# Optimization experiments

Measured on AMD Instinct MI355X. Metric: run time of the kernel, lower is better.

The kernel has to match this reference:

```python
"""Hybrid bidirectional encoder block with Hymba-style parallel head groups.

Input  x: (BATCH, SEQ, D_MODEL) float32.
Output   : (BATCH, SEQ, D_MODEL).

Per layer:
  h = RMSNorm(x); one combined input projection h @ w_in whose columns are split into
    group A (LongNet dilated sliding-window attention, 8 heads x 128) and
    group B (differential attention, 8 heads, q/k split into two 64-dim maps, v 128).
  Both groups use partial rotary (theta 500000) on the first quarter of each q/k head dim.
  Group A computes three (window, dilation) branches (128,1), (512,4), (2048,16) on
  stride-gathered keys (+-64 neighbours at distance multiples of the dilation) and merges
  them per position/head with weights proportional to their softmax denominators.
  Group B computes softmax(q1 k1) - lambda * softmax(q2 k2), weights v, per-head RMSNorm,
  scaled by (1 - lambda_init).
  Group outputs are concatenated and passed through one output projection; residual add.
  Then RMSNorm -> SwiGLU FFN -> residual add. One final RMSNorm.
"""
import math
import jax, jax.numpy as jnp
from jax import lax

D_MODEL = 2048
BATCH = 4
SEQ = 2048
DEPTH = 1

HEAD_DIM = 128
MIX_WIDTH = D_MODEL
A_HEADS = MIX_WIDTH // (2 * HEAD_DIM)
B_HEADS = MIX_WIDTH // (2 * HEAD_DIM)
A_WIDTH = A_HEADS * HEAD_DIM
B_WIDTH = B_HEADS * HEAD_DIM
DIFF_DIM = HEAD_DIM // 2
IN_WIDTH = 3 * A_WIDTH + 3 * B_WIDTH
DILATED_CONFIGS = ((128, 1), (512, 4), (2048, 16))
ROPE_THETA = 500000.0
ROPE_FRACTION = 4
D_FF = ((-(-8 * D_MODEL // 3) + 255) // 256) * 256
Q_BLOCK = 128
RMS_EPS = 1e-6
SUBLN_EPS = 1e-5
NEG_INF = -1e30


def rmsnorm(x, g, eps=RMS_EPS):
    xf = x.astype(jnp.float32)
    y = xf * lax.rsqrt(jnp.mean(xf * xf, axis=-1, keepdims=True) + eps)
    return (y * g.astype(jnp.float32)).astype(x.dtype)


def rope_tables(seq, rot_dim):
    inv_freq = ROPE_THETA ** (-jnp.arange(0, rot_dim, 2, dtype=jnp.float32) / rot_dim)
    ang = jnp.arange(seq, dtype=jnp.float32)[:, None] * inv_freq[None, :]
    return jnp.cos(ang), jnp.sin(ang)


def rope(x, cos, sin):
    r2 = cos.shape[-1]
    shape = (x.shape[1],) + (1,) * (x.ndim - 3) + (r2,)
    c, s = cos.reshape(shape), sin.reshape(shape)
    x1, x2 = x[..., :r2], x[..., r2:2 * r2]
    return jnp.concatenate([x1 * c - x2 * s, x2 * c + x1 * s, x[..., 2 * r2:]], axis=-1).astype(x.dtype)


def dilated_branch(q, k, v, dil, half):
    """Bidirectional dilated sliding window: query i attends to i + j*dil, |j| <= half.
    q,k,v: (B, S, H, Dh). Returns out (B, S, H, Dh) float32 and log-denominator (B, S, H)."""
    B, S, H, Dh = q.shape
    L = S // dil
    nb = -(-L // half)
    Lp = nb * half

    def by_residue(a):
        return a.reshape(B, L, dil, H, Dh).transpose(0, 2, 3, 1, 4)

    qs = jnp.pad(by_residue(q), ((0, 0), (0, 0), (0, 0), (0, Lp - L), (0, 0))).reshape(B, dil, H, nb, half, Dh)
    kpad = ((0, 0), (0, 0), (0, 0), (half, Lp - L + half), (0, 0))
    kp = jnp.pad(by_residue(k), kpad).reshape(B, dil, H, nb + 2, half, Dh)
    vp = jnp.pad(by_residue(v), kpad).reshape(B, dil, H, nb + 2, half, Dh)

    def band(a):
        return jnp.concatenate([a[:, :, :, :-2], a[:, :, :, 1:-1], a[:, :, :, 2:]], axis=4)

    kb, vb = band(kp), band(vp)
    s = jnp.einsum('brhnqe,brhnke->brhnqk', qs, kb, preferred_element_type=jnp.float32) * (Dh ** -0.5)
    blk = jnp.arange(nb)[:, None, None]
    qa = jnp.arange(half)[None, :, None]
    kj = jnp.arange(3 * half)[None, None, :]
    kpos = blk * half - half + kj
    dist = kj - half - qa
    mask = (jnp.abs(dist) <= half) & (kpos >= 0) & (kpos < L)
    s = jnp.where(mask, s, NEG_INF)
    m = jnp.max(s, axis=-1, keepdims=True)
    p = jnp.exp(s - m)
    den = jnp.sum(p, axis=-1)
    o = jnp.einsum('brhnqk,brhnke->brhnqe', p, vb.astype(jnp.float32)) / den[..., None]
    lse = m[..., 0] + jnp.log(den)
    o = o.reshape(B, dil, H, Lp, Dh)[:, :, :, :L].transpose(0, 3, 1, 2, 4).reshape(B, S, H, Dh)
    lse = lse.reshape(B, dil, H, Lp)[:, :, :, :L].transpose(0, 3, 1, 2).reshape(B, S, H)
    return o, lse


def dilated_attention(q, k, v):
    outs, lses = [], []
    for window, dil in DILATED_CONFIGS:
        o, lse = dilated_branch(q, k, v, dil, window // (2 * dil))
        outs.append(o)
        lses.append(lse)
    w = jax.nn.softmax(jnp.stack(lses, axis=0), axis=0)
    return jnp.einsum('gbsh,gbshe->bshe', w, jnp.stack(outs, axis=0))


def diff_attention(q, k, v, lam):
    """q,k: (B, S, H, 2, d); v: (B, S, H, 2d); dense bidirectional over 128-query blocks."""
    B, S, H, _, d = q.shape
    nqb = S // Q_BLOCK
    qb = q.reshape(B, nqb, Q_BLOCK, H, 2, d).transpose(1, 0, 3, 4, 2, 5)
    kt = k.transpose(0, 2, 3, 1, 4)
    vt = v.transpose(0, 2, 1, 3)

    def one_block(qblk):
        s = jnp.einsum('bhcqe,bhcke->bhcqk', qblk, kt, preferred_element_type=jnp.float32) * (d ** -0.5)
        p = jax.nn.softmax(s, axis=-1)
        a = p[:, :, 0] - lam * p[:, :, 1]
        return jnp.einsum('bhqk,bhke->bhqe', a, vt.astype(jnp.float32))

    o = lax.map(one_block, qb)
    return o.transpose(1, 0, 3, 2, 4).reshape(B, S, H, 2 * d)


def setup_inputs(seed: int = 0) -> dict:
    key = jax.random.key(seed)
    ks = jax.random.split(key, 11)
    f32 = jnp.float32

    def dense(k, shape):
        return jax.random.normal(k, shape, f32) * (shape[-2] ** -0.5)

    def gain(k, shape):
        return 1.0 + 0.02 * jax.random.normal(k, shape, f32)

    return {
        'x': jax.random.normal(ks[0], (BATCH, SEQ, D_MODEL), f32),
        'norm_attn': gain(ks[1], (DEPTH, D_MODEL)),
        'w_in': dense(ks[2], (DEPTH, D_MODEL, IN_WIDTH)),
        'lambda_qk': 0.1 * jax.random.normal(ks[3], (DEPTH, 4, DIFF_DIM), f32),
        'subln': gain(ks[4], (DEPTH, 2 * DIFF_DIM)),
        'w_out': dense(ks[5], (DEPTH, MIX_WIDTH, D_MODEL)),
        'norm_ffn': gain(ks[6], (DEPTH, D_MODEL)),
        'w_gate': dense(ks[7], (DEPTH, D_MODEL, D_FF)),
        'w_up': dense(ks[8], (DEPTH, D_MODEL, D_FF)),
        'w_down': dense(ks[9], (DEPTH, D_FF, D_MODEL)),
        'norm_final': gain(ks[10], (D_MODEL,)),
    }


def reference(x, norm_attn, w_in, lambda_qk, subln, w_out, norm_ffn, w_gate, w_up, w_down, norm_final):
    B, S, _ = x.shape
    cos_a, sin_a = rope_tables(S, HEAD_DIM // ROPE_FRACTION)
    cos_b, sin_b = rope_tables(S, DIFF_DIM // ROPE_FRACTION)
    splits = [A_WIDTH, 2 * A_WIDTH, 3 * A_WIDTH, 3 * A_WIDTH + B_WIDTH, 3 * A_WIDTH + 2 * B_WIDTH]
    for l in range(DEPTH):
        h = rmsnorm(x, norm_attn[l])
        proj = h @ w_in[l]
        qa, ka, va, qb, kb, vb = jnp.split(proj, splits, axis=-1)
        qa = rope(qa.reshape(B, S, A_HEADS, HEAD_DIM), cos_a, sin_a)
        ka = rope(ka.reshape(B, S, A_HEADS, HEAD_DIM), cos_a, sin_a)
        va = va.reshape(B, S, A_HEADS, HEAD_DIM)
        ya = dilated_attention(qa, ka, va).astype(x.dtype).reshape(B, S, A_WIDTH)
        lam_init = 0.8 - 0.6 * math.exp(-0.3 * l)
        lq = lambda_qk[l].astype(jnp.float32)
        lam = jnp.exp(jnp.sum(lq[0] * lq[1])) - jnp.exp(jnp.sum(lq[2] * lq[3])) + lam_init
        qb = rope(qb.reshape(B, S, B_HEADS, 2, DIFF_DIM), cos_b, sin_b)
        kb = rope(kb.reshape(B, S, B_HEADS, 2, DIFF_DIM), cos_b, sin_b)
        vb = vb.reshape(B, S, B_HEADS, 2 * DIFF_DIM)
        yb = diff_attention(qb, kb, vb, lam)
        yb = (rmsnorm(yb, subln[l], SUBLN_EPS) * (1.0 - lam_init)).astype(x.dtype).reshape(B, S, B_WIDTH)
        x = x + jnp.concatenate([ya, yb], axis=-1) @ w_out[l]
        h = rmsnorm(x, norm_ffn[l])
        x = x + (jax.nn.silu(h @ w_gate[l]) * (h @ w_up[l])) @ w_down[l]
    return rmsnorm(x, norm_final)
```

## Files before the change

kernel.hip:

```cpp
#include <hip/hip_runtime.h>
#include <hip/hip_cooperative_groups.h>
#include <hip/hip_bf16.h>
#include <cstdio>
#include <cstdint>
#include <cmath>
namespace cg = cooperative_groups;
__device__ __forceinline__ int mk_lane() { int l; asm volatile("v_mbcnt_lo_u32_b32 %0, -1, 0\n\tv_mbcnt_hi_u32_b32 %0, -1, %0" : "=v"(l)); return l & 63; }
namespace pg8 {
#define PG8_LAS __attribute__((address_space(3)))
typedef unsigned short bf16_t;
typedef short bf16x8 __attribute__((ext_vector_type(8)));
typedef float f32x4 __attribute__((ext_vector_type(4)));
typedef unsigned u32x4 __attribute__((ext_vector_type(4)));
constexpr int BM = 256, BK = 64, HALF = 128, HTB = HALF * BK * 2  , STAGE_BYTES = 8 * HTB, NXCD = 8, WGM = 8;

__host__ __device__ __forceinline__ int lds_byte(int r, int c) { const int st = (r >> 4) * 2 + (c >> 5), rr = r & 15, cc = c & 31, ob = rr * 64 + cc * 2; return st * 1024 + (ob ^ (((ob >> 9) & 1) << 5)); }
__host__ __device__ __forceinline__ void stage_rc(int b, int& R, int& C) { const int st = b / 1024, sb = b % 1024, swz = sb ^ (((sb >> 9) & 1) << 5); R = (st >> 1) * 16 + swz / 64; C = (st & 1) * 32 + (swz % 64) / 2; }
__host__ __device__ __forceinline__ int perm32(int rho) { const int n = rho >> 4, i = rho & 15; return 8 * (i >> 2) + 4 * n + (i & 3); }

struct Unit { int pm, pn, first, khalf, koff, nt, ul; };
struct Gemm { const bf16_t* A; const bf16_t* Bt; int M, N, K; };

struct StaticOrder {
    int nM, nN, nwg, G, c, dup, split_from, kh_bytes, kh_nt;
// ... 443 lines not shown
    od = __builtin_amdgcn_mfma_f32_32x32x16_bf16(pa2, PKV(l2, h2), od, 0, 0, 0);
    od = __builtin_amdgcn_mfma_f32_32x32x16_bf16(pa3, PKV(l3, h3), od, 0, 0, 0);
}
__device__ __forceinline__ void pv_d0(f32x16* o, int vb, bf16x8 pa0, bf16x8 pa1, bf16x8 pa2, bf16x8 pa3) {
    pv_one<0>(o[0], vb, pa0, pa1, pa2, pa3); pv_one<1>(o[1], vb, pa0, pa1, pa2, pa3); pv_one<2>(o[2], vb, pa0, pa1, pa2, pa3); pv_one<3>(o[3], vb, pa0, pa1, pa2, pa3);
}
template <int D0> __device__ __forceinline__ void pv_one32(f32x16& od, int vb, bf16x8 pa0, bf16x8 pa1) {
    const s16x4 l0 = tr_read<v_rd_off(D0, 0, 0)>(vb), h0 = tr_read<v_rd_off(D0, 0, 1)>(vb), l1 = tr_read<v_rd_off(D0, 1, 0)>(vb), h1 = tr_read<v_rd_off(D0, 1, 1)>(vb);
    asm volatile("s_waitcnt lgkmcnt(0)" ::: "memory"); SBAR();
    od = __builtin_amdgcn_mfma_f32_32x32x16_bf16(pa0, PKV(l0, h0), od, 0, 0, 0);
    od = __builtin_amdgcn_mfma_f32_32x32x16_bf16(pa1, PKV(l1, h1), od, 0, 0, 0);
}

typedef float f32x4c __attribute__((ext_vector_type(4)));
struct ConvJob {
    const float *w_gate, *w_up, *w_down, *w_out, *g_ffn; unsigned short *WGU, *WDN, *WOUT;
    int next, end, stride;
};
struct ConvItem { const float* W; unsigned short* dst; int N, K, k0, n0, drow; };
constexpr int CV_GU = 32 * 88, CV_DN = 88 * 32, CV_OUT = 32 * 32, CV_TOTAL = 2 * CV_GU + CV_DN + CV_OUT;
__device__ __forceinline__ ConvItem conv_item(const float* Jw_gate, const float* Jw_up, const float* Jw_down, const float* Jw_out, unsigned short* JWGU, unsigned short* JWDN, unsigned short* JWOUT, int q) {
    ConvItem it;
    const bool gu = q < 2 * CV_GU, dn = !gu && q < 2 * CV_GU + CV_DN; const int up = (q >= CV_GU) ? 1 : 0;
    const int rg = q - up * CV_GU, kbg = rg / 88, nbg = rg - kbg * 88;
    const int rd = gu ? 0 : (dn ? q - 2 * CV_GU : q - 2 * CV_GU - CV_DN), kbd = rd >> 5, nbd = rd & 31;
    it.W = gu ? (up ? Jw_up : Jw_gate) : (dn ? Jw_down : Jw_out);
    it.dst = gu ? JWGU : (dn ? JWDN : JWOUT);
    it.N = gu ? 5632 : 2048; it.K = dn ? 5632 : 2048;
    it.k0 = 64 * (gu ? kbg : kbd); it.n0 = 64 * (gu ? nbg : nbd);
    it.drow = gu ? 256 * (it.n0 >> 7) + 128 * up + (it.n0 & 127) : it.n0;
    return it;
}
__device__ __forceinline__ void attn_dense_body(const bf16* __restrict__ Qb, const bf16* __restrict__ Kh, const bf16* __restrict__ Vh,
                                                unsigned short* __restrict__ Ob, int ldo, int dbase, int seq, char* lds, const int wave_in, ConvJob& cj) {
    using S8 = SM<125000>;
    const int wid = wave_in, lane = mk_lane(), tid = wid * 64 + lane, r32 = lane & 31, hi = lane >> 5;
    bf16* V_lds = (bf16*)lds; bf16* K_lds = (bf16*)(lds + 2 * SHM_V);
    float* ws = (float*)(lds + 2 * SHM_V + 2 * SHM_K) + wid * 64; float* li_l = ws; float* al_l = ws + 32;
    float m_reg = -1e30f, l_reg = 0; f32x16 o[4] = {}; bf16x8 qr[4];
    const bf16* Qw = Qb + (long)(wid * QBLK + r32) * LDR + dbase * 16 + hi * 8;
#pragma unroll
    for (int d0 = 0; d0 < 4; ++d0) qr[d0] = *reinterpret_cast<const bf16x8*>(Qw + d0 * 16);
    const int sr = tid >> 4, sc = (tid & 15) * 8, vst0 = v_st(sr, sc), vst1 = v_st(32 + sr, sc);
    const int vb0 = (int)(uintptr_t)V_lds + v_rd_base(lane);
    struct { bf16x8 vs0, vs1, ks0; } sr_[2];
    const int krow = tid >> 3, kcol = dbase * 16 + (tid & 7) * 8, kst0 = KSWZ(krow, kcol * 2);
#define SLOAD(i, k0) do { sr_[i].vs0 = *reinterpret_cast<const bf16x8*>(&Vh[(long)((k0) + sr) * LDR + sc]); sr_[i].vs1 = *reinterpret_cast<const bf16x8*>(&Vh[(long)((k0) + 32 + sr) * LDR + sc]); \
    sr_[i].ks0 = *reinterpret_cast<const bf16x8*>(&Kh[(long)((k0) + krow) * LDR + kcol]); } while (0)
#define SWRITE(b, i) do { *(bf16x8*)((char*)V_lds + (b) * SHM_V + vst0) = sr_[i].vs0;          \
    *(bf16x8*)((char*)V_lds + (b) * SHM_V + vst1) = sr_[i].vs1;                              \
    *(bf16x8*)((char*)K_lds + (b) * SHM_K + kst0) = sr_[i].ks0; } while (0)
#define SWAIT() do {} while (0)
#define RESC(a) do { if (__any((a) < 1.f)) { if (hi == 0) al_l[r32] = (a); asm volatile("s_waitcnt lgkmcnt(0)" ::: "memory"); \
    _Pragma("unroll") for (int d = 0; d < 4; ++d) _Pragma("unroll") for (int r = 0; r < 16; ++r) o[d][r] *= al_l[crow(r, hi)]; } } while (0)
    f32x16 pA0, pA1, pB0, pB1; float mnA, mnB, alA, alB; bf16x8 pa0, pa1, pa2, pa3; const int NT = seq / KVBLK;
    const float* const jwg = cj.w_gate; const float* const jwu = cj.w_up; const float* const jwd = cj.w_down; const float* const jwo = cj.w_out;
    unsigned short* const jGU = cj.WGU; unsigned short* const jDN = cj.WDN; unsigned short* const jOUT = cj.WOUT; const int jnext = cj.next, jend = cj.end, jstride = cj.stride;
    float* cscr = (float*)(lds + SHM_ATTN); f32x4c cv0, cv1; int slot = 0;
#define CV_Q(k) (min(jnext + (k) * jstride, jend))
#define CV_LOAD(q) do { const ConvItem it_ = conv_item(jwg, jwu, jwd, jwo, jGU, jDN, jOUT, (q)); const float* s_ = it_.W + (size_t)(it_.k0 + (tid >> 3)) * it_.N + it_.n0 + 8 * (tid & 7); \
    cv0 = *(const f32x4c*)s_; cv1 = *(const f32x4c*)(s_ + 4); } while (0)
#define CV_WRITE() do { f32x4c* d_ = (f32x4c*)(cscr + (tid >> 3) * 64 + 8 * ((tid & 7) ^ ((tid >> 6) & 7))); d_[0] = cv0; d_[1] = cv1; } while (0)
#define CV_STORE(q) do { const ConvItem it_ = conv_item(jwg, jwu, jwd, jwo, jGU, jDN, jOUT, (q)); const int n_ = tid >> 3, c_ = tid & 7; const float* s_ = cscr + (8 * c_) * 64 + (n_ ^ (8 * c_)); \
    u32x4 o_; o_.x = cvtpk(s_[0], s_[64]); o_.y = cvtpk(s_[128], s_[192]); o_.z = cvtpk(s_[256], s_[320]); o_.w = cvtpk(s_[384], s_[448]); \
    *(u32x4*)(it_.dst + (size_t)(it_.drow + n_) * it_.K + it_.k0 + 8 * c_) = o_; } while (0)
#define CV_CONSUME() do { CV_WRITE(); const int qn_ = CV_Q(slot + 1); CV_LOAD(qn_); } while (0)
#define CV_FINISH() do { const int qc_ = CV_Q(slot); CV_STORE(qc_); ++slot; } while (0)
// ... 2 lines not shown
    SLOAD(SE, 0); asm volatile("s_waitcnt vmcnt(0)" ::: "memory"); SWRITE(0, SE); __syncthreads();
    qkt<4>(pA0, pA1, K_lds, qr, dbase, r32, hi); S8::partialSM(pA0, pA1, m_reg, mnA, alA);
    SLOAD(SO, KVBLK); if (2 < NT) SLOAD(SE, 2 * KVBLK);
    SWAIT(); SWRITE(1, SO); __syncthreads();
    for (int j = 1; j + 1 < NT; j += 2) {
        SBAR(); qkt<4>(pB0, pB1, (bf16*)((char*)K_lds + SHM_K), qr, dbase, r32, hi);
        finishSM(pA0, pA1, alA, l_reg, pa0, pa1, pa2, pa3); SBAR();
        SLOAD(SO, (j + 2) * KVBLK); SBAR();
        pv_d0(o, vb0, pa0, pa1, pa2, pa3); S8::partialSM(pB0, pB1, m_reg, mnB, alB);
        __syncthreads(); SWAIT(); SWRITE(0, SE);
        CV_CONSUME();
        RESC(alB); __syncthreads();
        CV_FINISH();
        SBAR(); qkt<4>(pA0, pA1, K_lds, qr, dbase, r32, hi);
        finishSM(pB0, pB1, alB, l_reg, pa0, pa1, pa2, pa3); SBAR();
        SLOAD(SE, min(j + 3, NT - 1) * KVBLK); SBAR();
        pv_d0(o, vb0 + (int)SHM_V, pa0, pa1, pa2, pa3); S8::partialSM(pA0, pA1, m_reg, mnA, alA);
        __syncthreads(); SWAIT(); SWRITE(1, SO);
        CV_CONSUME();
        RESC(alA); __syncthreads();
        CV_FINISH();
    }
    cj.next = min(jnext + slot * jstride, jend + jstride);
    SBAR(); qkt<4>(pB0, pB1, (bf16*)((char*)K_lds + SHM_K), qr, dbase, r32, hi);
    finishSM(pA0, pA1, alA, l_reg, pa0, pa1, pa2, pa3); SBAR();
    pv_d0(o, vb0, pa0, pa1, pa2, pa3); S8::partialSM(pB0, pB1, m_reg, mnB, alB);
    __syncthreads(); RESC(alB);
    finishSM(pB0, pB1, alB, l_reg, pa0, pa1, pa2, pa3); SBAR();
    pv_d0(o, vb0 + (int)SHM_V, pa0, pa1, pa2, pa3);
    if (hi == 0) li_l[r32] = l_reg; asm volatile("s_waitcnt lgkmcnt(0)" ::: "memory");
    float rli[16];
#pragma unroll
    for (int r = 0; r < 16; ++r) rli[r] = __builtin_amdgcn_rcpf(li_l[crow(r, hi)]);
    unsigned short* Ow = Ob + (long)(wid * QBLK) * ldo;
#pragma unroll
    for (int r = 0; r < 16; ++r) { int orow = crow(r, hi);
#pragma unroll
        for (int d0 = 0; d0 < 4; ++d0) Ow[(long)orow * ldo + d0 * 32 + r32] = f2bf1(o[d0][r] * rli[r]); }
#undef CV_LOAD
#undef CV_Q
#undef CV_STORE
#undef CV_WRITE
#undef CV_CONSUME
#undef CV_FINISH
#undef SLOAD
#undef SWRITE
#undef SWAIT
#undef RESC
}

__device__ __forceinline__ void swa_wave_unit(const bf16* __restrict__ base, long rstride, int qc, int kc, int vc, int t0, int L,
                                              unsigned short* __restrict__ Ob, long ostride, float* __restrict__ Lb, long lstride, char* lds_w, float* scr) {
    constexpr float SCALE = 0.088388347648318440f, C = SCALE * 1.4426950408889634f;
    const int lane = mk_lane(), r32 = lane & 31, hi = lane >> 5;
    bf16* K_lds = (bf16*)lds_w; char* V_lds = lds_w + 8192;
    bf16x8 qr[8];
    { const bf16* Qw = base + (long)(t0 + r32) * rstride + qc + hi * 8;
#pragma unroll
      for (int d0 = 0; d0 < 8; ++d0) qr[d0] = *reinterpret_cast<const bf16x8*>(Qw + d0 * 16); }
    const int srow = lane >> 4, scol = (lane & 15) * 8;
    const bf16* kbase = base + (long)srow * rstride + kc + scol; const bf16* vbase = base + (long)srow * rstride + vc + scol;
    bf16x8 st[2][8];
#define TILE_K0(i) (t0 - 64 + 32 * (i))
#define TILE_OK(i) (TILE_K0(i) >= 0 && TILE_K0(i) < L)
#define TILE_KC(i) (min(max(TILE_K0(i), 0), L - 32))
#define LD_TILE(buf, pbase, i) do { const bf16* p_ = (pbase) + (long)TILE_KC(i) * rstride; _Pragma("unroll") for (int j = 0; j < 8; ++j) st[buf][j] = *reinterpret_cast<const bf16x8*>(p_ + (long)(4 * j) * rstride); } while (0)
    f32x16 s[5];
    LD_TILE(0, kbase, 0);
#pragma unroll
    for (int i = 0; i < 5; ++i) {
        if (i < 4) LD_TILE((i + 1) & 1, kbase, i + 1); else LD_TILE((i + 1) & 1, vbase, 0);
// ... 25 lines not shown
    for (int i = 0; i < 5; ++i)
#pragma unroll
        for (int r = 0; r < 16; ++r) { s[i][r] = __builtin_amdgcn_exp2f(fmaf(s[i][r], C, mC)); l += s[i][r]; }
    { auto rr = __builtin_amdgcn_permlane32_swap(__float_as_uint(l), __float_as_uint(l), false, false);
      l = __uint_as_float(rr[0]) + __uint_as_float(rr[1]); }
    bf16x8 pa[5][2];
#pragma unroll
    for (int i = 0; i < 5; ++i) { PK4(s[i], 0, pa[i][0]); PK4(s[i], 8, pa[i][1]); }
    f32x16 o[4] = {};
    const int vb = (int)(uintptr_t)V_lds + v_rd_base(lane);
#pragma unroll
    for (int i = 0; i < 5; ++i) {
        if (i < 4) LD_TILE(i & 1, vbase, i + 1);
#pragma unroll
        for (int j = 0; j < 8; ++j) *(bf16x8*)(V_lds + v_st(4 * j + srow, scol)) = st[(i + 1) & 1][j];
        asm volatile("s_waitcnt lgkmcnt(0)" ::: "memory");
        pv_one32<0>(o[0], vb, pa[i][0], pa[i][1]); pv_one32<1>(o[1], vb, pa[i][0], pa[i][1]); pv_one32<2>(o[2], vb, pa[i][0], pa[i][1]); pv_one32<3>(o[3], vb, pa[i][0], pa[i][1]);
    }
#undef TILE_K0
#undef TILE_OK
#undef TILE_KC
#undef LD_TILE
    if (hi == 0) { scr[r32] = l; Lb[(long)(t0 + r32) * lstride] = m * SCALE + __logf(l); }
    asm volatile("s_waitcnt lgkmcnt(0)" ::: "memory");
    float rli[16];
#pragma unroll
    for (int r = 0; r < 16; ++r) rli[r] = __builtin_amdgcn_rcpf(scr[crow(r, hi)]);
#pragma unroll
    for (int r = 0; r < 16; ++r) { const long orow = (long)(t0 + crow(r, hi)) * ostride;
#pragma unroll
        for (int d0 = 0; d0 < 4; ++d0) Ob[orow + d0 * 32 + r32] = f2bf1(o[d0][r] * rli[r]); }
    asm volatile("s_waitcnt lgkmcnt(0)" ::: "memory");
}
__device__ __forceinline__ void swa_wg_unit(const bf16* __restrict__ QKVb, int gbr, int uidx, unsigned short* __restrict__ OAg, float* __restrict__ LSEg, char* lds, float* scr, const int wid) {
    constexpr float SCALE = 0.088388347648318440f, C = SCALE * 1.4426950408889634f;
    const int lane = mk_lane(), tid = wid * 64 + lane, r32 = lane & 31, hi = lane >> 5;
    const int dsh = 2 * gbr, dil = 1 << dsh, L = 2048 >> dsh, nblk = L >> 5; const bool big = nblk >= 8;
    const int upers = big ? (nblk >> 3) : 1; const int sub0 = big ? uidx / upers : 2 * uidx; const int qt0 = big ? (uidx % upers) * 8 : 0;
    const long rstride = (long)dil * LDR;
#define SUB_BASE(sub) (QKVb + ((size_t)((sub) >> (3 + dsh)) * 2048 + (((sub) >> 3) & (dil - 1))) * LDR + ((sub) & 7) * 128)
    const int srow = tid >> 4, scol = (tid & 15) * 8;
    bf16x8 kst[12], vst[12];
#pragma unroll
    for (int sl = 0; sl < 12; ++sl) {
        const int sub_s = big ? sub0 : sub0 + ((sl >> 2) & 1); const int kt_s = big ? min(max(qt0 - 2 + sl, 0), nblk - 1) : (sl & 3);
        const bf16* p_ = SUB_BASE(sub_s) + (long)(kt_s * 32 + srow) * rstride + scol;
        kst[sl] = *reinterpret_cast<const bf16x8*>(p_ + 1024);
    }
    const int sub_w = big ? sub0 : sub0 + (wid >> 2); const int qt = big ? qt0 + wid : (wid & 3); const int t0 = qt * 32;
    const bf16* base_w = SUB_BASE(sub_w);
    bf16x8 qr[8];
    { const bf16* Qw = base_w + (long)(t0 + r32) * rstride + hi * 8;
#pragma unroll
      for (int d0 = 0; d0 < 8; ++d0) qr[d0] = *reinterpret_cast<const bf16x8*>(Qw + d0 * 16); }
#pragma unroll
    for (int sl = 0; sl < 12; ++sl) *(bf16x8*)(lds + sl * 8192 + KSWZ(srow, scol * 2)) = kst[sl];
#pragma unroll
    for (int sl = 0; sl < 12; ++sl) {
        const int sub_s = big ? sub0 : sub0 + ((sl >> 2) & 1); const int kt_s = big ? min(max(qt0 - 2 + sl, 0), nblk - 1) : (sl & 3);
        const bf16* p_ = SUB_BASE(sub_s) + (long)(kt_s * 32 + srow) * rstride + scol;
        vst[sl] = *reinterpret_cast<const bf16x8*>(p_ + 2048);
    }
    __syncthreads();
    f32x16 s[5];
#pragma unroll
    for (int i = 0; i < 5; ++i) {
        const int kt = qt - 2 + i; const bool ok = kt >= 0 && kt < nblk;
        const int slot = big ? wid + i : 4 * (wid >> 2) + min(max(kt, 0), 3);
        const char* Ks = lds + slot * 8192;
        f32x16 p = f32x16{};
#pragma unroll
        for (int d0 = 0; d0 < 8; ++d0) { const int cb = (d0 * 16 + hi * 8) * 2;
            const bf16x8 b0 = *reinterpret_cast<const bf16x8*>(Ks + KSWZ(r32, cb));
            p = __builtin_amdgcn_mfma_f32_32x32x16_bf16(b0, qr[d0], p, 0, 0, 0); }
#pragma unroll
        for (int r = 0; r < 16; ++r) {
            bool keep = ok;
            if (i == 0) keep = keep && (crow(r, hi) >= r32);
            if (i == 4) keep = keep && (crow(r, hi) <= r32);
            s[i][r] = keep ? p[r] : -1e30f;
        }
    }
    float m = -1e30f;
#pragma unroll
    for (int i = 0; i < 5; ++i)
#pragma unroll
        for (int r = 0; r < 16; ++r) m = fmaxf(m, s[i][r]);
    { auto rr = __builtin_amdgcn_permlane32_swap(__float_as_uint(m), __float_as_uint(m), false, false);
      m = fmaxf(__uint_as_float(rr[0]), __uint_as_float(rr[1])); }
    const float mC = -m * C; float l = 0.f;
#pragma unroll
    for (int i = 0; i < 5; ++i)
// ... 15 lines not shown
        const int slot = big ? wid + i : 4 * (wid >> 2) + min(max(kt, 0), 3);
        const int vb = (int)(uintptr_t)(lds + slot * 8192) + v_rd_base(lane);
        pv_one32<0>(o[0], vb, pa[i][0], pa[i][1]); pv_one32<1>(o[1], vb, pa[i][0], pa[i][1]); pv_one32<2>(o[2], vb, pa[i][0], pa[i][1]); pv_one32<3>(o[3], vb, pa[i][0], pa[i][1]);
    }
    const size_t tok0 = ((size_t)(sub_w >> (3 + dsh)) * 2048 + ((sub_w >> 3) & (dil - 1))); const int hh = sub_w & 7;
    if (hi == 0) { scr[r32] = l; LSEg[(tok0 + (size_t)(t0 + r32) * dil) * 8 + hh] = m * SCALE + __logf(l); }
    asm volatile("s_waitcnt lgkmcnt(0)" ::: "memory");
    float rli[16];
#pragma unroll
    for (int r = 0; r < 16; ++r) rli[r] = __builtin_amdgcn_rcpf(scr[crow(r, hi)]);
#pragma unroll
    for (int r = 0; r < 16; ++r) { unsigned short* orow = OAg + (tok0 + (size_t)(t0 + crow(r, hi)) * dil) * 1024 + hh * 128;
#pragma unroll
        for (int d0 = 0; d0 < 4; ++d0) orow[d0 * 32 + r32] = f2bf1(o[d0][r] * rli[r]); }
    asm volatile("s_waitcnt lgkmcnt(0)" ::: "memory");
    __syncthreads();
#undef SUB_BASE
}
#undef SBAR
}
#ifndef MK_DUP_PHASE
#define MK_DUP_PHASE -1
#endif
#define NREP(k) (1 + (MK_DUP_PHASE == (k) ? 1 : 0))
#ifndef MK_ONE_LAUNCH
#define MK_ONE_LAUNCH 1
#endif
constexpr int NWAVES = 8;
constexpr int BATCH = 4, SEQ = 2048, DM = 2048, M = BATCH * SEQ, NIN = 6144, DFF = 5632, NGU = 2 * DFF, NHEAD = 8, HD = 128;
constexpr float RMS_EPS = 1e-6f, SUBLN_EPS = 1e-5f, LAM_INIT = 0.2f;
constexpr size_t MiB = 1u << 20;
constexpr size_t WS_SS1 = 0, WS_SS2 = 64 * 1024, WS_LSE = 1 * MiB;
constexpr size_t WS_QKV = 2 * MiB;
constexpr size_t WS_Y = 2 * MiB;
constexpr size_t WS_H = 34 * MiB;
constexpr size_t WS_WIN = 98 * MiB, WS_XN = 122 * MiB;
constexpr size_t WS_OA = 98 * MiB;
constexpr size_t WS_WOUT = 154 * MiB;
constexpr size_t WS_OB = 162 * MiB, WS_XG = 162 * MiB;
constexpr size_t WS_WGU = 194 * MiB, WS_WDN = 238 * MiB, WS_END = 260 * MiB;
static_assert(WS_H + (size_t)M * DFF * 2 <= WS_XG && WS_OA + (size_t)3 * M * 1024 * 2 <= WS_WOUT && WS_WDN + (size_t)DM * DFF * 2 <= WS_END && WS_WGU + (size_t)NGU * DM * 2 <= WS_WDN && WS_QKV + (size_t)M * NIN * 2 <= WS_WIN, "d_ws map");
constexpr int RING_BYTES = 131072, LDS_BYTES = 147456, MISC_OFF = 139264;
constexpr size_t WS_BAR = 128 * 1024, WS_CNT = 144 * 1024, WS_FLAG = 152 * 1024, BAR_BYTES = 32 * 1024;

#define GAS __attribute__((address_space(1)))
#define LAS __attribute__((address_space(3)))
typedef unsigned short bf16;
typedef unsigned v4u __attribute__((ext_vector_type(4)));
typedef float f32x4 __attribute__((ext_vector_type(4)));
#define LDS_WAIT() asm volatile("s_waitcnt lgkmcnt(0)" ::: "memory")
__device__ __forceinline__ unsigned f2bf(float f) { unsigned u = __builtin_bit_cast(unsigned, f); return (u + 0x7fffu + ((u >> 16) & 1u)) >> 16; }
__device__ __forceinline__ unsigned pk2(float lo, float hi) { return f2bf(lo) | (f2bf(hi) << 16); }
__device__ __forceinline__ float bflo(unsigned w) { return __uint_as_float(w << 16); }
__device__ __forceinline__ float bfhi(unsigned w) { return __uint_as_float(w & 0xffff0000u); }
__device__ __forceinline__ float wave_sum(float v) {
#pragma unroll
    for (int o = 1; o < 64; o <<= 1) v += __shfl_xor(v, o);
    return v;
}
__device__ __forceinline__ void transpose_item(const float* W, int K, int N, bf16* WT, int k0, int n0, int dst_row0, LAS float* scr, int lane, const float* ks = nullptr) {
    float wv[32];
#pragma unroll
    for (int i = 0; i < 32; ++i) { const int kk = 2 * i + (lane >> 5); wv[i] = W[(size_t)(k0 + kk) * N + n0 + (lane & 31)]; }
#pragma unroll
    for (int i = 0; i < 32; ++i) { const int kk = 2 * i + (lane >> 5); scr[kk * 33 + (lane & 31)] = wv[i]; }
    LDS_WAIT(); asm volatile("" ::: "memory");
    const int c = lane & 7;
    f32x4 g0 = {1.f, 1.f, 1.f, 1.f}, g1 = {1.f, 1.f, 1.f, 1.f};
    if (ks) { g0 = *(const f32x4*)(ks + k0 + 8 * c); g1 = *(const f32x4*)(ks + k0 + 8 * c + 4); }
#pragma unroll
    for (int j = 0; j < 4; ++j) { const int n = (lane >> 3) + 8 * j; const LAS float* s = scr + (8 * c) * 33 + n;
        v4u o; o.x = pk2(s[0 * 33] * g0.x, s[1 * 33] * g0.y); o.y = pk2(s[2 * 33] * g0.z, s[3 * 33] * g0.w); o.z = pk2(s[4 * 33] * g1.x, s[5 * 33] * g1.y); o.w = pk2(s[6 * 33] * g1.z, s[7 * 33] * g1.w);
        *(GAS v4u*)(WT + (size_t)(dst_row0 + n) * K + k0 + 8 * c) = o; }
    LDS_WAIT(); asm volatile("" ::: "memory");
}

// ... 90 lines not shown
    XcdBarrier bar; bar.bar = (unsigned*)(ws + WS_BAR); bar.x = 0; bar.st = nullptr;
    if (hi_ph - lo > 1) bar = xcd_barrier_post((unsigned*)(ws + WS_BAR), (volatile LAS unsigned*)(ldsl + MISC_OFF), wave);
    if (lo < -1000) cg::this_grid().sync();
#define SEAM(k) do { if (IN(k) && IN((k) + 1)) { for (int rb = 0; rb < (MK_DUP_PHASE == 30 ? 3 : 1); ++rb) xcd_barrier(bar, wave); } } while (0)

    if (IN(0)) for (int rep = 0; rep < NREP(0); ++rep) { const int lane = mk_lane(), tid = wave * 64 + lane;
        LAS float* scr = (LAS float*)(ldsl + wave * 16384);
        constexpr int I_IN = (DM / 64) * (NIN / 32), I_OUT = (DM / 64) * (DM / 32);
        for (int it = gw; it < I_IN; it += NGW) {
            if (it < I_IN) { const int nblk = NIN / 32, kb = it / nblk, nb = it % nblk; transpose_item(w_in, DM, NIN, WIN, 64 * kb, 32 * nb, 32 * nb, scr, lane); }
            else { const int r = it - I_IN; const int nblk = DM / 32, kb = r / nblk, nb = r % nblk; transpose_item(w_out, DM, DM, WOUT, 64 * kb, 32 * nb, 32 * nb, scr, lane); }
        }
        for (int m = gw; m < M; m += NGW) {
            const GAS f32x4* xr = (const GAS f32x4*)(x + (size_t)m * DM) + lane;
            f32x4 v[8]; float s = 0.f;
#pragma unroll
            for (int j = 0; j < 8; ++j) { v[j] = xr[64 * j]; s += (v[j].x * v[j].x + v[j].y * v[j].y) + (v[j].z * v[j].z + v[j].w * v[j].w); }
            const float rstd = 1.0f / sqrtf(wave_sum(s) * (1.f / DM) + RMS_EPS);
            GAS unsigned long long* o8 = (GAS unsigned long long*)(XN + (size_t)m * DM) + lane;
#pragma unroll
            for (int j = 0; j < 8; ++j) { const f32x4 gg = *((const GAS f32x4*)g_attn + lane + 64 * j);
                o8[64 * j] = (unsigned long long)pk2(v[j].x * rstd * gg.x, v[j].y * rstd * gg.y) | ((unsigned long long)pk2(v[j].z * rstd * gg.z, v[j].w * rstd * gg.w) << 32); }
        }
        for (int i = bx * (NWAVES * 64) + tid; i < M; i += G * NWAVES * 64) { SS1[i] = 0.f; SS2[i] = 0.f; }
    }
    SEAM(0);
    if (IN(1)) {
        pg8::Gemm g{XN, WIN, M, NIN, DM}; pg8::StaticOrder S; S.init(M, NIN, G, bx); S.dup = NREP(1);
        pg8::EpiQKV E{QKV, NIN};
        pg8::gemm_phase<pg8::EpiQKV, pg8::StaticOrder, true, true>(ldsl, g, S, E, wave);
    }
    SEAM(1);
    if (IN(2)) { const int lane = mk_lane();
        att::ConvJob cj{w_gate, w_up, w_down, w_out, g_ffn, WGU, WDN, WOUT, vcu, vcu + G * ((att::CV_TOTAL - 1 - vcu) / G), G};
        for (int uu = vcu; uu < BATCH * NHEAD * 2 * (SEQ / 256) * NREP(20); uu += G) { const int u = uu & 511;
            const int qb = u & 7, c = u >> 8, h = (u >> 3) & 7, b = (u >> 6) & 3;
            const att::bf16* rowb = (const att::bf16*)QKV + (size_t)b * SEQ * NIN;
            att::attn_dense_body(rowb + (size_t)qb * 256 * NIN + 3072 + h * HD, rowb + 4096 + h * HD, rowb + 5120 + h * HD,
                                 OB + (size_t)c * M * 1024 + ((size_t)b * SEQ + qb * 256) * 1024 + h * HD, 1024, 4 * c, SEQ, (char*)lds, wave, cj);
        }
        __syncthreads();
        {
            char* lds_w = (char*)lds + wave * 16384; float* scr = (float*)((char*)lds + RING_BYTES) + wave * 64;
            LAS float* tscr = (LAS float*)(ldsl + wave * 16384);
            constexpr int I_G = (DM / 64) * (DFF / 32), I_D = (DFF / 64) * (DM / 32);
#define CONV_ITEMS() do { for (int it = gw; it < 2 * I_G + I_D; it += NGW) { \
                if (it < 2 * I_G) { const int up = it >= I_G; const int r = it - up * I_G; const int nblk = DFF / 32, kb = r / nblk, nb = r % nblk, n0 = 32 * nb; \
                    transpose_item(up ? w_up : w_gate, DM, DFF, WGU, 64 * kb, n0, 256 * (n0 >> 7) + 128 * up + (n0 & 127), tscr, lane, g_ffn); } \
                else { const int r = it - 2 * I_G; const int nblk = DM / 32, kb = r / nblk, nb = r % nblk; transpose_item(w_down, DFF, DM, WDN, 64 * kb, 32 * nb, 32 * nb, tscr, lane); } } } while (0)
            for (int uu = vcu; uu < 768 * NREP(21); uu += G) { const int u = uu % 768;
                const int gbr = u >> 8, uidx = u & 255;
                att::swa_wg_unit((const att::bf16*)QKV, gbr, uidx, OA + (size_t)gbr * M * 1024, LSE + (size_t)gbr * M * 8, (char*)lds, scr, wave);
            }
#undef CONV_ITEMS
        }
        __syncthreads();
    }
    SEAM(2);
    if (IN(3)) for (int rep = 0; rep < NREP(3); ++rep) { const int lane = mk_lane();
        float lam;
        { const float a = lambda_qk[lane] * lambda_qk[64 + lane], b2 = lambda_qk[128 + lane] * lambda_qk[192 + lane];
          lam = __expf(wave_sum(a)) - __expf(wave_sum(b2)) + LAM_INIT; }
        for (int m = gw; m < M; m += NGW) {
#pragma unroll
            for (int j = 0; j < 2; ++j) {
                const int ch = j * 64 + lane, col = ch * 8, h = ch >> 4;
                const float l0 = LSE[(size_t)m * 8 + h], l1 = LSE[(size_t)(M + m) * 8 + h], l2 = LSE[(size_t)(2 * M + m) * 8 + h];
                const float mx = fmaxf(l0, fmaxf(l1, l2)); float w0 = __expf(l0 - mx), w1 = __expf(l1 - mx), w2 = __expf(l2 - mx);
                const float inv = 1.0f / (w0 + w1 + w2); w0 *= inv; w1 *= inv; w2 *= inv;
                const v4u a0 = *(const GAS v4u*)(OA + (size_t)m * 1024 + col), a1 = *(const GAS v4u*)(OA + ((size_t)M + m) * 1024 + col), a2 = *(const GAS v4u*)(OA + ((size_t)2 * M + m) * 1024 + col);
                v4u ya;
#pragma unroll
                for (int i = 0; i < 4; ++i) ya[i] = pk2(w0 * bflo(a0[i]) + w1 * bflo(a1[i]) + w2 * bflo(a2[i]), w0 * bfhi(a0[i]) + w1 * bfhi(a1[i]) + w2 * bfhi(a2[i]));
                *(GAS v4u*)(Y + (size_t)m * DM + col) = ya;
                const v4u b0 = *(const GAS v4u*)(OB + (size_t)m * 1024 + col), b1 = *(const GAS v4u*)(OB + ((size_t)M + m) * 1024 + col);
                float d[8]; float ssq = 0.f;
#pragma unroll
                for (int i = 0; i < 4; ++i) { d[2 * i] = bflo(b0[i]) - lam * bflo(b1[i]); d[2 * i + 1] = bfhi(b0[i]) - lam * bfhi(b1[i]); ssq += d[2 * i] * d[2 * i] + d[2 * i + 1] * d[2 * i + 1]; }
                ssq += __shfl_xor(ssq, 1); ssq += __shfl_xor(ssq, 2); ssq += __shfl_xor(ssq, 4); ssq += __shfl_xor(ssq, 8);
                const float rs = (1.0f - LAM_INIT) / sqrtf(ssq * (1.f / HD) + SUBLN_EPS);
                const f32x4 s0 = *(const GAS f32x4*)(subln + (col & 127)), s1 = *(const GAS f32x4*)(subln + (col & 127) + 4);
                v4u yb; yb.x = pk2(d[0] * rs * s0.x, d[1] * rs * s0.y); yb.y = pk2(d[2] * rs * s0.z, d[3] * rs * s0.w); yb.z = pk2(d[4] * rs * s1.x, d[5] * rs * s1.y); yb.w = pk2(d[6] * rs * s1.z, d[7] * rs * s1.w);
                *(GAS v4u*)(Y + (size_t)m * DM + 1024 + col) = yb;
            }
        }
    }
    SEAM(3);
    if (IN(4)) {
        pg8::Gemm g{Y, WOUT, M, DM, DM}; pg8::StaticOrder S; S.init(M, DM, G, bx); S.dup = NREP(4);
        pg8::EpiOut E{x, XG, g_ffn, SS1, DM};
        pg8::gemm_phase<pg8::EpiOut, pg8::StaticOrder, true, true>(ldsl, g, S, E, wave);
    }
    SEAM(4);
    if (IN(5)) {
        pg8::Gemm g{XG, WGU, M, NGU, DM}; pg8::StaticOrder S; S.init(M, NGU, G, bx); S.dup = NREP(5);
        S.split_from = -1  ; S.kh_bytes = (DM / 2) * 2; S.kh_nt = DM / 128;
        pg8::EpiGateUp E{HB, DFF, SS1, 1.0f / DM, RMS_EPS, (pg8::f32x4*)(ws + WS_Y), (unsigned*)(ws + WS_FLAG)};
        pg8::gemm_phase<pg8::EpiGateUp, pg8::StaticOrder, true, true>(ldsl, g, S, E, wave);
    }
    SEAM(5);
    if (IN(6)) {
        pg8::Gemm g{HB, WDN, M, DM, DFF}; pg8::StaticOrder S; S.init(M, DM, G, bx);
        pg8::EpiDownNorm E{XG, g_ffn, out, g_final, SS2, (unsigned*)(ws + WS_CNT), DM, 1.0f / DM, RMS_EPS};
        pg8::gemm_phase<pg8::EpiDownNorm, pg8::StaticOrder, false, true>(ldsl, g, S, E, wave);
    }
#undef IN
#undef SEAM
}

extern "C" void kernel_launch(void* const* d_in, const int* in_sizes, int n_in, void* d_out, int out_size, void* d_ws, size_t ws_size, hipStream_t stream) {
    static int grid = 0;
    if (grid == 0) {
        if (n_in != 11 || in_sizes[0] != M * DM || out_size != M * DM || ws_size < WS_END) { fprintf(stderr, "kernel_launch: shape/workspace mismatch (n_in %d, in0 %d, out %d, ws %zu)\n", n_in, n_in > 0 ? in_sizes[0] : -1, out_size, ws_size); grid = -1; return; }
        int dev = 0, cus = 0, per_cu = 0;
        if (hipGetDevice(&dev) != hipSuccess || hipDeviceGetAttribute(&cus, hipDeviceAttributeMultiprocessorCount, dev) != hipSuccess) { grid = -1; return; }
        if (hipFuncSetAttribute((const void*)mk_fwd, hipFuncAttributeMaxDynamicSharedMemorySize, LDS_BYTES) != hipSuccess) { fprintf(stderr, "kernel_launch: hipFuncSetAttribute failed\n"); grid = -1; return; }
        if (hipOccupancyMaxActiveBlocksPerMultiprocessor(&per_cu, (const void*)mk_fwd, NWAVES * 64, LDS_BYTES) != hipSuccess || per_cu < 1) { fprintf(stderr, "kernel_launch: occupancy query says %d\n", per_cu); per_cu = 1; }
        (void)hipGetLastError();
        grid = cus;
        if (grid != 256) { fprintf(stderr, "kernel_launch: this kernel needs a 256-CU device (got %d)\n", cus); grid = -1; return; }
// ... 19 lines not shown
```

Baseline: 941.2 us.

## Fuse diff-attn combine into attention epilogue and replace combine phase with group barriers

Each block now owns one (batch, head, q-block) group. The two differential-attention softmax passes are combined in LDS, with lambda subtraction and per-head RMSNorm done in the epilogue and written straight to Y. The dilated-branch units are remapped so the eight blocks of a group cover all three branches for their rows. A per-group atomic counter then replaces the grid-wide seam, so the LSE-weighted branch merge runs locally. This removes the OB round trip and one global barrier phase, but adds spin waits, a larger LDS footprint and a fixed block-to-work mapping.

```diff
diff --git a/kernel.hip b/kernel.hip
--- a/kernel.hip
+++ b/kernel.hip
@@ -499,7 +499,8 @@
     return it;
 }
 __device__ __forceinline__ void attn_dense_body(const bf16* __restrict__ Qb, const bf16* __restrict__ Kh, const bf16* __restrict__ Vh,
-                                                unsigned short* __restrict__ Ob, int ldo, int dbase, int seq, char* lds, const int wave_in, ConvJob& cj) {
+                                                unsigned short* __restrict__ Ob, int ldo, int dbase, int seq, char* lds, const int wave_in, ConvJob& cj,
+                                                const bool second, unsigned short* __restrict__ Yb, const float lam, const float* __restrict__ subln) {
     using S8 = SM<125000>;
     const int wid = wave_in, lane = mk_lane(), tid = wid * 64 + lane, r32 = lane & 31, hi = lane >> 5;
     bf16* V_lds = (bf16*)lds; bf16* K_lds = (bf16*)(lds + 2 * SHM_V);
@@ -568,11 +569,31 @@
     float rli[16];
 #pragma unroll
     for (int r = 0; r < 16; ++r) rli[r] = __builtin_amdgcn_rcpf(li_l[crow(r, hi)]);
-    unsigned short* Ow = Ob + (long)(wid * QBLK) * ldo;
-#pragma unroll
-    for (int r = 0; r < 16; ++r) { int orow = crow(r, hi);
-#pragma unroll
-        for (int d0 = 0; d0 < 4; ++d0) Ow[(long)orow * ldo + d0 * 32 + r32] = f2bf1(o[d0][r] * rli[r]); }
+    unsigned short* Ow = (unsigned short*)(lds + SHM_ATTN + 16384) + wid * 4096;
+    if (!second) {
+#pragma unroll
+        for (int r = 0; r < 16; ++r) { int orow = crow(r, hi);
+#pragma unroll
+            for (int d0 = 0; d0 < 4; ++d0) Ow[orow * 128 + d0 * 32 + r32] = f2bf1(o[d0][r] * rli[r]); }
+        asm volatile("s_waitcnt lgkmcnt(0)" ::: "memory");
+    } else {
+        float ssq[16];
+#pragma unroll
+        for (int r = 0; r < 16; ++r) { const int orow = crow(r, hi); ssq[r] = 0.f;
+#pragma unroll
+            for (int d0 = 0; d0 < 4; ++d0) { const float o0 = __uint_as_float((unsigned)Ow[orow * 128 + d0 * 32 + r32] << 16);
+                const float d = o0 - lam * (o[d0][r] * rli[r]); o[d0][r] = d; ssq[r] += d * d; } }
+#pragma unroll
+        for (int r = 0; r < 16; ++r) { float v = ssq[r]; v += __shfl_xor(v, 1); v += __shfl_xor(v, 2); v += __shfl_xor(v, 4); v += __shfl_xor(v, 8); v += __shfl_xor(v, 16); ssq[r] = v; }
+        float sl[4];
+#pragma unroll
+        for (int d0 = 0; d0 < 4; ++d0) sl[d0] = subln[d0 * 32 + r32] * 0.8f;
+        unsigned short* Yw = Yb + (long)(wid * QBLK) * 2048;
+#pragma unroll
+        for (int r = 0; r < 16; ++r) { const int orow = crow(r, hi); const float rs = 1.0f / sqrtf(ssq[r] * (1.0f / 128.0f) + 1e-5f);
+#pragma unroll
+            for (int d0 = 0; d0 < 4; ++d0) Yw[(long)orow * 2048 + d0 * 32 + r32] = f2bf1(o[d0][r] * rs * sl[d0]); }
+    }
 #undef CV_LOAD
 #undef CV_Q
 #undef CV_STORE
@@ -664,22 +685,21 @@
         for (int d0 = 0; d0 < 4; ++d0) Ob[orow + d0 * 32 + r32] = f2bf1(o[d0][r] * rli[r]); }
     asm volatile("s_waitcnt lgkmcnt(0)" ::: "memory");
 }
-__device__ __forceinline__ void swa_wg_unit(const bf16* __restrict__ QKVb, int gbr, int uidx, unsigned short* __restrict__ OAg, float* __restrict__ LSEg, char* lds, float* scr, const int wid) {
+__device__ __forceinline__ void swa_wg_unit(const bf16* __restrict__ QKVb, int gbr, int sub0, int qt0, int sstep, unsigned short* __restrict__ OAg, float* __restrict__ LSEg, char* lds, float* scr, const int wid) {
     constexpr float SCALE = 0.088388347648318440f, C = SCALE * 1.4426950408889634f;
     const int lane = mk_lane(), tid = wid * 64 + lane, r32 = lane & 31, hi = lane >> 5;
     const int dsh = 2 * gbr, dil = 1 << dsh, L = 2048 >> dsh, nblk = L >> 5; const bool big = nblk >= 8;
-    const int upers = big ? (nblk >> 3) : 1; const int sub0 = big ? uidx / upers : 2 * uidx; const int qt0 = big ? (uidx % upers) * 8 : 0;
     const long rstride = (long)dil * LDR;
 #define SUB_BASE(sub) (QKVb + ((size_t)((sub) >> (3 + dsh)) * 2048 + (((sub) >> 3) & (dil - 1))) * LDR + ((sub) & 7) * 128)
     const int srow = tid >> 4, scol = (tid & 15) * 8;
     bf16x8 kst[12], vst[12];
 #pragma unroll
     for (int sl = 0; sl < 12; ++sl) {
-        const int sub_s = big ? sub0 : sub0 + ((sl >> 2) & 1); const int kt_s = big ? min(max(qt0 - 2 + sl, 0), nblk - 1) : (sl & 3);
+        const int sub_s = big ? sub0 : sub0 + ((sl >> 2) & 1) * sstep; const int kt_s = big ? min(max(qt0 - 2 + sl, 0), nblk - 1) : (sl & 3);
         const bf16* p_ = SUB_BASE(sub_s) + (long)(kt_s * 32 + srow) * rstride + scol;
         kst[sl] = *reinterpret_cast<const bf16x8*>(p_ + 1024);
     }
-    const int sub_w = big ? sub0 : sub0 + (wid >> 2); const int qt = big ? qt0 + wid : (wid & 3); const int t0 = qt * 32;
+    const int sub_w = big ? sub0 : sub0 + (wid >> 2) * sstep; const int qt = big ? qt0 + wid : (wid & 3); const int t0 = qt * 32;
     const bf16* base_w = SUB_BASE(sub_w);
     bf16x8 qr[8];
     { const bf16* Qw = base_w + (long)(t0 + r32) * rstride + hi * 8;
@@ -689,7 +709,7 @@
     for (int sl = 0; sl < 12; ++sl) *(bf16x8*)(lds + sl * 8192 + KSWZ(srow, scol * 2)) = kst[sl];
 #pragma unroll
     for (int sl = 0; sl < 12; ++sl) {
-        const int sub_s = big ? sub0 : sub0 + ((sl >> 2) & 1); const int kt_s = big ? min(max(qt0 - 2 + sl, 0), nblk - 1) : (sl & 3);
+        const int sub_s = big ? sub0 : sub0 + ((sl >> 2) & 1) * sstep; const int kt_s = big ? min(max(qt0 - 2 + sl, 0), nblk - 1) : (sl & 3);
         const bf16* p_ = SUB_BASE(sub_s) + (long)(kt_s * 32 + srow) * rstride + scol;
         vst[sl] = *reinterpret_cast<const bf16x8*>(p_ + 2048);
     }
@@ -771,16 +791,16 @@
 constexpr size_t MiB = 1u << 20;
 constexpr size_t WS_SS1 = 0, WS_SS2 = 64 * 1024, WS_LSE = 1 * MiB;
 constexpr size_t WS_QKV = 2 * MiB;
-constexpr size_t WS_Y = 2 * MiB;
+constexpr size_t WS_Y = 162 * MiB;
 constexpr size_t WS_H = 34 * MiB;
 constexpr size_t WS_WIN = 98 * MiB, WS_XN = 122 * MiB;
 constexpr size_t WS_OA = 98 * MiB;
 constexpr size_t WS_WOUT = 154 * MiB;
-constexpr size_t WS_OB = 162 * MiB, WS_XG = 162 * MiB;
+constexpr size_t WS_OB = 162 * MiB, WS_XG = 2 * MiB;
 constexpr size_t WS_WGU = 194 * MiB, WS_WDN = 238 * MiB, WS_END = 260 * MiB;
-static_assert(WS_H + (size_t)M * DFF * 2 <= WS_XG && WS_OA + (size_t)3 * M * 1024 * 2 <= WS_WOUT && WS_WDN + (size_t)DM * DFF * 2 <= WS_END && WS_WGU + (size_t)NGU * DM * 2 <= WS_WDN && WS_QKV + (size_t)M * NIN * 2 <= WS_WIN, "d_ws map");
-constexpr int RING_BYTES = 131072, LDS_BYTES = 147456, MISC_OFF = 139264;
-constexpr size_t WS_BAR = 128 * 1024, WS_CNT = 144 * 1024, WS_FLAG = 152 * 1024, BAR_BYTES = 32 * 1024;
+static_assert(WS_H + (size_t)M * DFF * 2 <= WS_WOUT && WS_XG + (size_t)M * DM * 2 <= WS_H && WS_Y + (size_t)M * DM * 2 <= WS_WGU && WS_OA + (size_t)3 * M * 1024 * 2 <= WS_WOUT && WS_WDN + (size_t)DM * DFF * 2 <= WS_END && WS_WGU + (size_t)NGU * DM * 2 <= WS_WDN && WS_QKV + (size_t)M * NIN * 2 <= WS_WIN, "d_ws map");
+constexpr int RING_BYTES = 131072, LDS_BYTES = 163840, MISC_OFF = 163584;
+constexpr size_t WS_BAR = 128 * 1024, WS_CNT = 144 * 1024, WS_FLAG = 152 * 1024, WS_GRP = 160 * 1024, BAR_BYTES = 40 * 1024;
 
 #define GAS __attribute__((address_space(1)))
 #define LAS __attribute__((address_space(3)))
@@ -937,60 +957,49 @@
     }
     SEAM(1);
     if (IN(2)) { const int lane = mk_lane();
-        att::ConvJob cj{w_gate, w_up, w_down, w_out, g_ffn, WGU, WDN, WOUT, vcu, vcu + G * ((att::CV_TOTAL - 1 - vcu) / G), G};
-        for (int uu = vcu; uu < BATCH * NHEAD * 2 * (SEQ / 256) * NREP(20); uu += G) { const int u = uu & 511;
-            const int qb = u & 7, c = u >> 8, h = (u >> 3) & 7, b = (u >> 6) & 3;
-            const att::bf16* rowb = (const att::bf16*)QKV + (size_t)b * SEQ * NIN;
-            att::attn_dense_body(rowb + (size_t)qb * 256 * NIN + 3072 + h * HD, rowb + 4096 + h * HD, rowb + 5120 + h * HD,
-                                 OB + (size_t)c * M * 1024 + ((size_t)b * SEQ + qb * 256) * 1024 + h * HD, 1024, 4 * c, SEQ, (char*)lds, wave, cj);
-        }
-        __syncthreads();
-        {
-            char* lds_w = (char*)lds + wave * 16384; float* scr = (float*)((char*)lds + RING_BYTES) + wave * 64;
-            LAS float* tscr = (LAS float*)(ldsl + wave * 16384);
-            constexpr int I_G = (DM / 64) * (DFF / 32), I_D = (DFF / 64) * (DM / 32);
-#define CONV_ITEMS() do { for (int it = gw; it < 2 * I_G + I_D; it += NGW) { \
-                if (it < 2 * I_G) { const int up = it >= I_G; const int r = it - up * I_G; const int nblk = DFF / 32, kb = r / nblk, nb = r % nblk, n0 = 32 * nb; \
-                    transpose_item(up ? w_up : w_gate, DM, DFF, WGU, 64 * kb, n0, 256 * (n0 >> 7) + 128 * up + (n0 & 127), tscr, lane, g_ffn); } \
-                else { const int r = it - 2 * I_G; const int nblk = DM / 32, kb = r / nblk, nb = r % nblk; transpose_item(w_down, DFF, DM, WDN, 64 * kb, 32 * nb, 32 * nb, tscr, lane); } } } while (0)
-            for (int uu = vcu; uu < 768 * NREP(21); uu += G) { const int u = uu % 768;
-                const int gbr = u >> 8, uidx = u & 255;
-                att::swa_wg_unit((const att::bf16*)QKV, gbr, uidx, OA + (size_t)gbr * M * 1024, LSE + (size_t)gbr * M * 8, (char*)lds, scr, wave);
-            }
-#undef CONV_ITEMS
-        }
-        __syncthreads();
-    }
-    SEAM(2);
-    if (IN(3)) for (int rep = 0; rep < NREP(3); ++rep) { const int lane = mk_lane();
         float lam;
         { const float a = lambda_qk[lane] * lambda_qk[64 + lane], b2 = lambda_qk[128 + lane] * lambda_qk[192 + lane];
           lam = __expf(wave_sum(a)) - __expf(wave_sum(b2)) + LAM_INIT; }
-        for (int m = gw; m < M; m += NGW) {
-#pragma unroll
-            for (int j = 0; j < 2; ++j) {
-                const int ch = j * 64 + lane, col = ch * 8, h = ch >> 4;
-                const float l0 = LSE[(size_t)m * 8 + h], l1 = LSE[(size_t)(M + m) * 8 + h], l2 = LSE[(size_t)(2 * M + m) * 8 + h];
-                const float mx = fmaxf(l0, fmaxf(l1, l2)); float w0 = __expf(l0 - mx), w1 = __expf(l1 - mx), w2 = __expf(l2 - mx);
-                const float inv = 1.0f / (w0 + w1 + w2); w0 *= inv; w1 *= inv; w2 *= inv;
-                const v4u a0 = *(const GAS v4u*)(OA + (size_t)m * 1024 + col), a1 = *(const GAS v4u*)(OA + ((size_t)M + m) * 1024 + col), a2 = *(const GAS v4u*)(OA + ((size_t)2 * M + m) * 1024 + col);
-                v4u ya;
-#pragma unroll
-                for (int i = 0; i < 4; ++i) ya[i] = pk2(w0 * bflo(a0[i]) + w1 * bflo(a1[i]) + w2 * bflo(a2[i]), w0 * bfhi(a0[i]) + w1 * bfhi(a1[i]) + w2 * bfhi(a2[i]));
-                *(GAS v4u*)(Y + (size_t)m * DM + col) = ya;
-                const v4u b0 = *(const GAS v4u*)(OB + (size_t)m * 1024 + col), b1 = *(const GAS v4u*)(OB + ((size_t)M + m) * 1024 + col);
-                float d[8]; float ssq = 0.f;
-#pragma unroll
-                for (int i = 0; i < 4; ++i) { d[2 * i] = bflo(b0[i]) - lam * bflo(b1[i]); d[2 * i + 1] = bfhi(b0[i]) - lam * bfhi(b1[i]); ssq += d[2 * i] * d[2 * i] + d[2 * i + 1] * d[2 * i + 1]; }
-                ssq += __shfl_xor(ssq, 1); ssq += __shfl_xor(ssq, 2); ssq += __shfl_xor(ssq, 4); ssq += __shfl_xor(ssq, 8);
-                const float rs = (1.0f - LAM_INIT) / sqrtf(ssq * (1.f / HD) + SUBLN_EPS);
-                const f32x4 s0 = *(const GAS f32x4*)(subln + (col & 127)), s1 = *(const GAS f32x4*)(subln + (col & 127) + 4);
-                v4u yb; yb.x = pk2(d[0] * rs * s0.x, d[1] * rs * s0.y); yb.y = pk2(d[2] * rs * s0.z, d[3] * rs * s0.w); yb.z = pk2(d[4] * rs * s1.x, d[5] * rs * s1.y); yb.w = pk2(d[6] * rs * s1.z, d[7] * rs * s1.w);
-                *(GAS v4u*)(Y + (size_t)m * DM + 1024 + col) = yb;
-            }
+        const int grp = vcu >> 3, k = vcu & 7, gb = grp >> 3, gh = grp & 7;
+        const att::bf16* rowb = (const att::bf16*)QKV + (size_t)gb * SEQ * NIN;
+        att::ConvJob cj{w_gate, w_up, w_down, w_out, g_ffn, WGU, WDN, WOUT, vcu, vcu + G * ((att::CV_TOTAL - 1 - vcu) / G), G};
+        for (int i = 0; i < 2 * NREP(20); ++i) {
+            const int c = i & 1;
+            att::attn_dense_body(rowb + (size_t)k * 256 * NIN + 3072 + gh * HD, rowb + 4096 + gh * HD, rowb + 5120 + gh * HD, nullptr, 1024, 4 * c, SEQ, (char*)lds, wave, cj,
+                                 c == 1, Y + ((size_t)gb * SEQ + k * 256) * DM + 1024 + gh * HD, lam, subln);
         }
-    }
-    SEAM(3);
+        __syncthreads();
+        { float* scr = (float*)((char*)lds + RING_BYTES) + wave * 64;
+          for (int rep = 0; rep < NREP(21); ++rep) {
+            att::swa_wg_unit((const att::bf16*)QKV, 0, gb * 8 + gh, 8 * k, 0, OA, LSE, (char*)lds, scr, wave);
+            att::swa_wg_unit((const att::bf16*)QKV, 1, (gb * 4 + (k >> 1)) * 8 + gh, 8 * (k & 1), 0, OA + (size_t)M * 1024, LSE + (size_t)M * 8, (char*)lds, scr, wave);
+            att::swa_wg_unit((const att::bf16*)QKV, 2, (gb * 16 + 2 * k) * 8 + gh, 0, 8, OA + (size_t)2 * M * 1024, LSE + (size_t)2 * M * 8, (char*)lds, scr, wave);
+          } }
+        asm volatile("s_waitcnt vmcnt(0)" ::: "memory"); __syncthreads();
+        if (wave == 0 && lane == 0) {
+            unsigned* gc = (unsigned*)(ws + WS_GRP) + 64 * grp;
+            __builtin_amdgcn_fence(__ATOMIC_RELEASE, "agent"); asm volatile("s_waitcnt vmcnt(0)" ::: "memory");
+            __hip_atomic_fetch_add(gc, 1u, __ATOMIC_RELAXED, __HIP_MEMORY_SCOPE_AGENT);
+            unsigned sp = 0; while (__hip_atomic_load(gc, __ATOMIC_RELAXED, __HIP_MEMORY_SCOPE_AGENT) < 8u) { __builtin_amdgcn_s_sleep(2); if (++sp > (1u << 22)) break; }
+            __builtin_amdgcn_fence(__ATOMIC_ACQUIRE, "agent"); asm volatile("s_waitcnt vmcnt(0)" ::: "memory");
+        }
+        __syncthreads();
+        { const int col = (lane & 15) * 8;
+#pragma unroll 2
+          for (int it = 0; it < 8; ++it) {
+            const size_t m = (size_t)gb * SEQ + k * 256 + wave * 32 + it * 4 + (lane >> 4);
+            const float l0 = LSE[m * 8 + gh], l1 = LSE[((size_t)M + m) * 8 + gh], l2 = LSE[((size_t)2 * M + m) * 8 + gh];
+            const float mx = fmaxf(l0, fmaxf(l1, l2)); float w0 = __expf(l0 - mx), w1 = __expf(l1 - mx), w2 = __expf(l2 - mx);
+            const float inv = 1.0f / (w0 + w1 + w2); w0 *= inv; w1 *= inv; w2 *= inv;
+            const v4u a0 = *(const GAS v4u*)(OA + m * 1024 + gh * HD + col), a1 = *(const GAS v4u*)(OA + ((size_t)M + m) * 1024 + gh * HD + col), a2 = *(const GAS v4u*)(OA + ((size_t)2 * M + m) * 1024 + gh * HD + col);
+            v4u ya;
+#pragma unroll
+            for (int i = 0; i < 4; ++i) ya[i] = pk2(w0 * bflo(a0[i]) + w1 * bflo(a1[i]) + w2 * bflo(a2[i]), w0 * bfhi(a0[i]) + w1 * bfhi(a1[i]) + w2 * bfhi(a2[i]));
+            *(GAS v4u*)(Y + m * DM + gh * HD + col) = ya;
+          } }
+        __syncthreads();
+    }
+    SEAM(2);
     if (IN(4)) {
         pg8::Gemm g{Y, WOUT, M, DM, DM}; pg8::StaticOrder S; S.init(M, DM, G, bx); S.dup = NREP(4);
         pg8::EpiOut E{x, XG, g_ffn, SS1, DM};
```

Measured after the change: 934.2 us. Within noise of the previous version (-0.7%).
